# Optimization experiments

Measured on AMD Instinct MI355X. Metric: run time of the kernel, lower is better.

The kernel has to match this reference:

```python
"""Hybrid streaming-encoder trunk: 4 interleaved single-mixer layers with sandwich RMSNorm.

Layer i uses token mixer (i mod 2):
  mixer A (even layers): chunked gMLP spatial gating unit. Within blocks of 128 positions,
      u * (W_s v + b_s) with a learned 128x128 position-mixing matrix per head group, masked
      block-lower-triangular at CHUNK granularity (chunk-causal).
  mixer B (odd layers): multi-scale causal pooling mixer (PoolFormer style). Four channel
      groups take the trailing mean over 2/4/8/16 positions minus the token itself
      (cumulative-sum form), then a per-group linear map and a per-channel scale.
Each mixer branch is widened Mamba-block style: the single input projection also produces a
SiLU gate path of the branch width that multiplies the branch output before the single output
projection. There is no separate channel mixer.
Each layer: x <- x + RMSNorm_post(Mixer(RMSNorm_pre(x))).

Inputs:  x (BATCH, SEQ, D_MODEL) float32 plus per-layer parameters.
Output:  (BATCH, SEQ, D_MODEL).
"""
import jax, jax.numpy as jnp
from jax import lax

D_MODEL = 1024
BATCH = 8
SEQ = 4096
DEPTH = 4

CHUNK = 64
N_MIXERS = 2
EXPAND = 2
BRANCH = EXPAND * D_MODEL
GMLP_BLOCK = 128
A_GROUPS = 8
A_GROUP_DIM = BRANCH // A_GROUPS
POOL_WINDOWS = (2, 4, 8, 16)
B_GROUPS = len(POOL_WINDOWS)
B_GROUP_DIM = BRANCH // B_GROUPS
N_A = (DEPTH + 1) // 2
N_B = DEPTH // 2
EPS = 1e-6


def rms_norm(x, g):
    xf = x.astype(jnp.float32)
    y = xf * lax.rsqrt(jnp.mean(xf * xf, axis=-1, keepdims=True) + EPS)
    return (y * g.astype(jnp.float32)).astype(x.dtype)


def layer_norm(x, g, b):
    xf = x.astype(jnp.float32)
    mu = jnp.mean(xf, axis=-1, keepdims=True)
    xc = xf - mu
    y = xc * lax.rsqrt(jnp.mean(xc * xc, axis=-1, keepdims=True) + EPS)
    return (y * g.astype(jnp.float32) + b.astype(jnp.float32)).astype(x.dtype)


def spatial_mask():
    p = jnp.arange(GMLP_BLOCK)
    return (p[None, :] // CHUNK) <= (p[:, None] // CHUNK)


def gmlp_mixer(h, w_in, ln_g, ln_b, w_s, b_s, w_out):
    B, S, _ = h.shape
    proj = h @ w_in
    u, v, z = jnp.split(proj, 3, axis=-1)
    u = jax.nn.gelu(u)
    v = layer_norm(jax.nn.gelu(v), ln_g, ln_b)
    vb = v.reshape(B, S // GMLP_BLOCK, GMLP_BLOCK, A_GROUPS, A_GROUP_DIM)
    w = jnp.where(spatial_mask()[None], w_s, jnp.zeros_like(w_s))
    mixed = jnp.einsum('gpq,bnqgc->bnpgc', w, vb)
    mixed = mixed + jnp.transpose(b_s)[None, None, :, :, None]
    mixed = mixed.reshape(B, S, BRANCH)
    y = u * mixed * jax.nn.silu(z)
    return y @ w_out


def pool_mixer(h, w_in, w_grp, scale, w_out):
    B, S, _ = h.shape
    proj = h @ w_in
    xb, z = jnp.split(proj, 2, axis=-1)
    xf = xb.astype(jnp.float32)
    cs = jnp.concatenate([jnp.zeros((B, 1, BRANCH), jnp.float32),
                          jnp.cumsum(xf, axis=1)], axis=1)
    upper = cs[:, 1:]
    t1 = jnp.arange(1, S + 1, dtype=jnp.int32)
    outs = []
    for gi, win in enumerate(POOL_WINDOWS):
        sl = slice(gi * B_GROUP_DIM, (gi + 1) * B_GROUP_DIM)
        lower = jnp.pad(cs[:, :S + 1 - win, sl], ((0, 0), (win - 1, 0), (0, 0)))
        count = jnp.minimum(t1, win).astype(jnp.float32)[None, :, None]
        pooled = (upper[:, :, sl] - lower) / count - xf[:, :, sl]
        outs.append(jnp.einsum('bsc,cd->bsd', pooled.astype(xb.dtype), w_grp[gi]))
    mixed = jnp.concatenate(outs, axis=-1) * scale
    y = mixed * jax.nn.silu(z)
    return y @ w_out


def setup_inputs(seed: int = 0) -> dict:
    key = jax.random.key(seed)
    ks = jax.random.split(key, 16)
    f32 = jnp.float32
    nrm = lambda k, shape, s: jax.random.normal(k, shape, f32) * s
    return {
        "x": nrm(ks[0], (BATCH, SEQ, D_MODEL), 1.0),
        "norm_pre": 1.0 + nrm(ks[1], (DEPTH, D_MODEL), 0.05),
        "norm_post": 1.0 + nrm(ks[2], (DEPTH, D_MODEL), 0.05),
        "a_w_in": nrm(ks[3], (N_A, D_MODEL, 3 * BRANCH), D_MODEL ** -0.5),
        "a_ln_g": 1.0 + nrm(ks[4], (N_A, BRANCH), 0.05),
        "a_ln_b": nrm(ks[5], (N_A, BRANCH), 0.02),
        "a_w_s": nrm(ks[6], (N_A, A_GROUPS, GMLP_BLOCK, GMLP_BLOCK), GMLP_BLOCK ** -0.5),
        "a_b_s": 1.0 + nrm(ks[7], (N_A, A_GROUPS, GMLP_BLOCK), 0.05),
        "a_w_out": nrm(ks[8], (N_A, BRANCH, D_MODEL), BRANCH ** -0.5),
        "b_w_in": nrm(ks[9], (N_B, D_MODEL, 2 * BRANCH), D_MODEL ** -0.5),
        "b_w_grp": nrm(ks[10], (N_B, B_GROUPS, B_GROUP_DIM, B_GROUP_DIM), B_GROUP_DIM ** -0.5),
        "b_scale": 1.0 + nrm(ks[11], (N_B, BRANCH), 0.1),
        "b_w_out": nrm(ks[12], (N_B, BRANCH, D_MODEL), BRANCH ** -0.5),
    }


def reference(x, norm_pre, norm_post, a_w_in, a_ln_g, a_ln_b, a_w_s, a_b_s, a_w_out,
              b_w_in, b_w_grp, b_scale, b_w_out):
    for i in range(DEPTH):
        h = rms_norm(x, norm_pre[i])
        j = i // N_MIXERS
        if i % N_MIXERS == 0:
            out = gmlp_mixer(h, a_w_in[j], a_ln_g[j], a_ln_b[j], a_w_s[j], a_b_s[j], a_w_out[j])
        else:
            out = pool_mixer(h, b_w_in[j], b_w_grp[j], b_scale[j], b_w_out[j])
        x = x + rms_norm(out, norm_post[i])
    return x
```

## Files before the change

### kernel.hip

```cpp
#include <hip/hip_runtime.h>
#include <hip/hip_cooperative_groups.h>
#include <cstdio>
#include <cstdint>
namespace cg = cooperative_groups;

#define LAS __attribute__((address_space(3)))
typedef unsigned short bf16_t;
typedef short bf16x8 __attribute__((ext_vector_type(8)));
typedef float f32x4 __attribute__((ext_vector_type(4)));
typedef float f32x2 __attribute__((ext_vector_type(2)));
typedef unsigned u32x4 __attribute__((ext_vector_type(4)));
typedef unsigned u32x2 __attribute__((ext_vector_type(2)));

constexpr int DM = 1024, BATCH = 8, SEQ = 4096, DEPTH = 4, EB = 2048, MTOK = BATCH * SEQ;
constexpr float EPS = 1e-6f;
constexpr int NWAVES = 8, NTHREADS = 512;

constexpr size_t MiB = 1u << 20;
constexpr size_t WS_WA_IN = 0;
constexpr size_t WS_WA_OUT = 24 * MiB;
constexpr size_t WS_WB_IN = 32 * MiB;
constexpr size_t WS_WB_GRP = 48 * MiB;
constexpr size_t WS_WB_OUT = 52 * MiB;
constexpr size_t WS_WS = 60 * MiB;
constexpr size_t WS_H = 61 * MiB;
constexpr size_t WS_BUF0 = 125 * MiB;
constexpr size_t WS_BUF1 = 253 * MiB;
constexpr size_t WS_BUF2 = 381 * MiB;
constexpr size_t WS_END = 509 * MiB;

namespace pg8 {
constexpr int BM = 256, BK = 64, HALF = 128, HTB = HALF * BK * 2, STAGE_BYTES = 8 * HTB, NXCD = 8, WGM = 8;
__host__ __device__ __forceinline__ int lds_byte(int r, int c) { const int st = (r >> 4) * 2 + (c >> 5), rr = r & 15, cc = c & 31, ob = rr * 64 + cc * 2; return st * 1024 + (ob ^ (((ob >> 9) & 1) << 5)); }
__host__ __device__ __forceinline__ void stage_rc(int b, int& R, int& C) { const int st = b / 1024, sb = b % 1024, swz = sb ^ (((sb >> 9) & 1) << 5); R = (st >> 1) * 16 + swz / 64; C = (st & 1) * 32 + (swz % 64) / 2; }
__host__ __device__ __forceinline__ int perm32(int rho) { const int n = rho >> 4, i = rho & 15; return 8 * (i >> 2) + 4 * n + (i & 3); }

struct Unit { int pm, pn; };
struct Gemm { const bf16_t* A; const bf16_t* Bt; int M, N, K, lda, a_gdiv, a_goff; };

struct StaticOrder {
    int nM, nN, nwg, G, c;
    __host__ __device__ void init(int M, int N, int G_, int c_) { nM = M / BM; nN = N / BM; nwg = nM * nN; G = G_; c = c_; }
    __host__ __device__ bool next(int i, Unit& u) const {
        const long L = (long)i * G + c; if (L >= nwg) return false;
        int wgid = (int)L; { const int q = nwg / NXCD, r = nwg % NXCD, xcd = wgid % NXCD, off = wgid / NXCD; wgid = (xcd < r ? xcd * (q + 1) : r * (q + 1) + (xcd - r) * q) + off; }
        const int nig = WGM * nN, gid = wgid / nig, fm = gid * WGM, gsz = (nM - fm) < WGM ? (nM - fm) : WGM;
        u.pm = fm + ((wgid % nig) % gsz); u.pn = (wgid % nig) / gsz; return true;
    }
};

__device__ __forceinline__ unsigned cvt_pk_bf16(float lo, float hi) { unsigned r; asm volatile("v_cvt_pk_bf16_f32 %0, %1, %2" : "=v"(r) : "v"(lo), "v"(hi)); return r; }
__device__ __forceinline__ float bf_lo(unsigned w) { return __uint_as_float(w << 16); }
__device__ __forceinline__ float bf_hi(unsigned w) { return __uint_as_float(w & 0xffff0000u); }
__device__ __forceinline__ float gelu_f(float x) { const float a = x * (1.0f + 0.044715f * x * x) * (-2.0f * 0.7978845608028654f * 1.4426950408889634f); return x * __builtin_amdgcn_rcpf(1.0f + __builtin_amdgcn_exp2f(a)); }
__device__ __forceinline__ float silu_f(float x) { return x * __builtin_amdgcn_rcpf(1.0f + __builtin_amdgcn_exp2f(x * -1.4426950408889634f)); }
__device__ __forceinline__ f32x4 gelu4(f32x4 v) { return (f32x4){gelu_f(v[0]), gelu_f(v[1]), gelu_f(v[2]), gelu_f(v[3])}; }
__device__ __forceinline__ f32x4 silu4(f32x4 v) { return (f32x4){silu_f(v[0]), silu_f(v[1]), silu_f(v[2]), silu_f(v[3])}; }
__device__ __forceinline__ u32x4 pack8(f32x4 a, f32x4 b) { u32x4 w; w.x = cvt_pk_bf16(a[0], a[1]); w.y = cvt_pk_bf16(a[2], a[3]); w.z = cvt_pk_bf16(b[0], b[1]); w.w = cvt_pk_bf16(b[2], b[3]); return w; }

struct EpiA1 {
    static constexpr bool PERM = true;
    bf16_t* V; bf16_t* UZ; f32x2* stats;
    __device__ __forceinline__ void operator()(const f32x4 (&acc)[2][2][4][2], const Unit& u, int wr, int wc, int fr, int fq) const {
        const int row0 = u.pm * BM + wr * 64 + fr;
        if (u.pn < 8) {
            const int col0 = u.pn * BM + wc * 32 + 8 * fq;
#pragma unroll
            for (int ai = 0; ai < 2; ++ai)
#pragma unroll
                for (int m = 0; m < 4; ++m) {
                    const int row = row0 + ai * HALF + m * 16; float s1 = 0.f, s2 = 0.f;
#pragma unroll
                    for (int bj = 0; bj < 2; ++bj) {
                        const f32x4 v0 = gelu4(acc[ai][bj][m][0]), v1 = gelu4(acc[ai][bj][m][1]);
                        s1 += ((v0[0] + v0[1]) + (v0[2] + v0[3])) + ((v1[0] + v1[1]) + (v1[2] + v1[3]));
                        s2 += ((v0[0] * v0[0] + v0[1] * v0[1]) + (v0[2] * v0[2] + v0[3] * v0[3])) + ((v1[0] * v1[0] + v1[1] * v1[1]) + (v1[2] * v1[2] + v1[3] * v1[3]));
                        *(u32x4*)(V + (size_t)row * EB + col0 + bj * HALF) = pack8(v0, v1);
                    }
                    s1 += __shfl_xor(s1, 16); s1 += __shfl_xor(s1, 32); s2 += __shfl_xor(s2, 16); s2 += __shfl_xor(s2, 32);
                    if (fq == 0) stats[((size_t)row * 8 + u.pn) * 4 + wc] = (f32x2){s1, s2};
                }
        } else {
            const int col0 = (u.pn - 8) * HALF + wc * 32 + 8 * fq;
#pragma unroll
            for (int ai = 0; ai < 2; ++ai)
#pragma unroll
                for (int m = 0; m < 4; ++m) {
                    const int row = row0 + ai * HALF + m * 16;
                    const f32x4 v0 = gelu4(acc[ai][0][m][0]) * silu4(acc[ai][1][m][0]), v1 = gelu4(acc[ai][0][m][1]) * silu4(acc[ai][1][m][1]);
                    *(u32x4*)(UZ + (size_t)row * EB + col0) = pack8(v0, v1);
                }
        }
    }
};
struct EpiB1 {
    static constexpr bool PERM = true;
    bf16_t* XB; bf16_t* SZ;
    __device__ __forceinline__ void operator()(const f32x4 (&acc)[2][2][4][2], const Unit& u, int wr, int wc, int fr, int fq) const {
        const int row0 = u.pm * BM + wr * 64 + fr; const bool isz = u.pn >= 8;
        bf16_t* O = isz ? SZ : XB; const int col0 = (u.pn & 7) * BM + wc * 32 + 8 * fq;
#pragma unroll
        for (int ai = 0; ai < 2; ++ai)
#pragma unroll
            for (int m = 0; m < 4; ++m) {
                const int row = row0 + ai * HALF + m * 16;
#pragma unroll
                for (int bj = 0; bj < 2; ++bj) {
                    f32x4 v0 = acc[ai][bj][m][0], v1 = acc[ai][bj][m][1];
                    if (isz) { v0 = silu4(v0); v1 = silu4(v1); }
                    *(u32x4*)(O + (size_t)row * EB + col0 + bj * HALF) = pack8(v0, v1);
                }
            }
    }
};
struct EpiB2 {
    static constexpr bool PERM = true;
    bf16_t* Y; const float* scale;
    __device__ __forceinline__ void operator()(const f32x4 (&acc)[2][2][4][2], const Unit& u, int wr, int wc, int fr, int fq) const {
        const int row0 = u.pm * BM + wr * 64 + fr; const int col0 = u.pn * BM + wc * 32 + 8 * fq;
        f32x4 sc[2][2];
#pragma unroll
        for (int bj = 0; bj < 2; ++bj) { sc[bj][0] = *(const f32x4*)(scale + col0 + bj * HALF); sc[bj][1] = *(const f32x4*)(scale + col0 + bj * HALF + 4); }
#pragma unroll
        for (int ai = 0; ai < 2; ++ai)
#pragma unroll
            for (int m = 0; m < 4; ++m) {
                const int row = row0 + ai * HALF + m * 16;
#pragma unroll
                for (int bj = 0; bj < 2; ++bj) {
                    u32x4* p = (u32x4*)(Y + (size_t)row * EB + col0 + bj * HALF); const u32x4 z = *p;
                    f32x4 v0 = acc[ai][bj][m][0] * sc[bj][0], v1 = acc[ai][bj][m][1] * sc[bj][1];
                    v0 = v0 * (f32x4){bf_lo(z.x), bf_hi(z.x), bf_lo(z.y), bf_hi(z.y)}; v1 = v1 * (f32x4){bf_lo(z.z), bf_hi(z.z), bf_lo(z.w), bf_hi(z.w)};
                    *p = pack8(v0, v1);
                }
            }
    }
};
struct EpiF32 {
    static constexpr bool PERM = false;
    float* C;
    __device__ __forceinline__ void operator()(const f32x4 (&acc)[2][2][4][2], const Unit& u, int wr, int wc, int fr, int fq) const {
        const int row0 = u.pm * BM + wr * 64 + fr, col0 = u.pn * BM + wc * 32 + 4 * fq;
#pragma unroll
        for (int ai = 0; ai < 2; ++ai)
#pragma unroll
            for (int m = 0; m < 4; ++m) { float* rowp = C + (size_t)(row0 + ai * HALF + m * 16) * DM + col0;
#pragma unroll
                for (int bj = 0; bj < 2; ++bj)
#pragma unroll
                    for (int n = 0; n < 2; ++n) *(f32x4*)(rowp + bj * HALF + n * 16) = acc[ai][bj][m][n]; }
    }
};

template <class Epi, bool ALIGN_EPI = true>
__device__ __forceinline__ void gemm_phase(LAS unsigned char* lds, const Gemm g, const StaticOrder& S, const Epi& E) {
    int tid = threadIdx.x; asm volatile("" : "+v"(tid));
    const int wid = __builtin_amdgcn_readfirstlane(tid >> 6), lane = tid & 63, wr = wid >> 2, wc = wid & 3, fr = lane & 15, fq = lane >> 4;
    const int K = g.K, nt = K / BK, lda = g.lda;
    unsigned voffA[2], voffB[2];
#pragma unroll
    for (int i = 0; i < 2; ++i) { int R, C; stage_rc(tid * 16 + i * 8192, R, C); const int Rb = Epi::PERM ? ((R & ~31) + perm32(R & 31)) : R;
        voffA[i] = (unsigned)(R * lda + C) * 2u; voffB[i] = (unsigned)(Rb * K + C) * 2u; }
    const size_t kstep = (size_t)(BK * 2);
    const size_t hstepA = (size_t)HALF * lda * 2, hstepB = (size_t)HALF * K * 2;
    const unsigned ldsw = (unsigned)wid * 1024u;
    const int aoff = lds_byte(wr * 64 + fr, fq * 8), boff = lds_byte(wc * 32 + fr, fq * 8);
#define PG8_APTR(u) ((const char*)g.A + ((size_t)(u).pm * BM * lda + (size_t)(g.a_gdiv ? ((u).pn / g.a_gdiv) * g.a_goff : 0)) * 2)
#define PG8_BPTR(u) ((const char*)g.Bt + (size_t)(u).pn * BM * K * 2)
#define PG8_SA(b, h) (((b) * 2 + (h)) * HTB)
#define PG8_SB(b, h) ((4 + (b) * 2 + (h)) * HTB)
#define PG8_STAGE(bufoff, gbase, voff) do { _Pragma("unroll") for (int _i = 0; _i < 2; ++_i) \
        __builtin_amdgcn_global_load_lds((const unsigned*)((const char*)(gbase) + (voff)[_i]), (LAS unsigned*)(lds + (bufoff) + ldsw + _i * 8192), 16, 0, 0); } while (0)
#define PG8_LDA(dst, b, h) do { _Pragma("unroll") for (int m = 0; m < 4; ++m) _Pragma("unroll") for (int k = 0; k < 2; ++k) dst[m][k] = *(const LAS bf16x8*)(lds + PG8_SA(b, h) + aoff + m * 2048 + k * 1024); } while (0)
#define PG8_LDB(dst, b, h) do { _Pragma("unroll") for (int n = 0; n < 2; ++n) _Pragma("unroll") for (int k = 0; k < 2; ++k) dst[n][k] = *(const LAS bf16x8*)(lds + PG8_SB(b, h) + boff + n * 2048 + k * 1024); } while (0)
#define PG8_MMA(ai, bj, At, Bt) do { __builtin_amdgcn_s_setprio(1); _Pragma("unroll") for (int m = 0; m < 4; ++m) _Pragma("unroll") for (int n = 0; n < 2; ++n) _Pragma("unroll") for (int k = 0; k < 2; ++k) \
        acc[ai][bj][m][n] = __builtin_amdgcn_mfma_f32_16x16x32_bf16(Bt[n][k], At[m][k], acc[ai][bj][m][n], 0, 0, 0); __builtin_amdgcn_s_setprio(0); } while (0)
#define PG8_WAIT_V(n) asm volatile("s_waitcnt vmcnt(" #n ")" ::: "memory")
#define PG8_WAIT_L(n) asm volatile("s_waitcnt lgkmcnt(" #n ")" ::: "memory")
#define PG8_BAR __builtin_amdgcn_s_barrier()
#define PG8_SCHED __builtin_amdgcn_sched_barrier(0)
    Unit cur, nxt; int ui = 0;
    if (!S.next(0, cur)) return;
    f32x4 acc[2][2][4][2];
#pragma unroll
    for (int a = 0; a < 2; ++a)
#pragma unroll
        for (int b = 0; b < 2; ++b)
#pragma unroll
            for (int m = 0; m < 4; ++m)
#pragma unroll
                for (int n = 0; n < 2; ++n) acc[a][b][m][n] = (f32x4){0.f, 0.f, 0.f, 0.f};
    bf16x8 At[4][2], B0[2][2], B1[2][2];
    const char* cA = PG8_APTR(cur); const char* cB = PG8_BPTR(cur);
    PG8_STAGE(PG8_SB(0, 0), cB, voffB); PG8_STAGE(PG8_SB(0, 1), cB + hstepB, voffB); PG8_STAGE(PG8_SA(0, 0), cA, voffA); PG8_STAGE(PG8_SA(0, 1), cA + hstepA, voffA);
    if (wr == 1) PG8_BAR;
    PG8_WAIT_V(2); PG8_BAR;
    PG8_STAGE(PG8_SB(1, 0), cB + kstep, voffB); PG8_STAGE(PG8_SA(1, 0), cA + kstep, voffA); PG8_STAGE(PG8_SB(1, 1), cB + hstepB + kstep, voffB);
    PG8_WAIT_V(6); PG8_BAR;
    for (;;) {
        const bool has_next = S.next(ui + 1, nxt);
        const char* nA = has_next ? PG8_APTR(nxt) : cA; const char* nB = has_next ? PG8_BPTR(nxt) : cB;
        for (int t = 0; t < nt; t += 2) {
            const bool last = (t == nt - 2);
            const char* a1 = cA + (size_t)(t + 1) * kstep;
            const char* a2 = last ? nA : cA + (size_t)(t + 2) * kstep; const char* b2 = last ? nB : cB + (size_t)(t + 2) * kstep;
            const char* a3 = a2 + kstep; const char* b3 = b2 + kstep;
            PG8_LDB(B0, 0, 0); PG8_LDB(B1, 0, 1); PG8_SCHED; PG8_LDA(At, 0, 0); PG8_STAGE(PG8_SA(1, 1), a1 + hstepA, voffA);
            PG8_WAIT_V(8); PG8_WAIT_L(0); PG8_BAR; PG8_MMA(0, 0, At, B0); PG8_MMA(0, 1, At, B1); PG8_BAR; PG8_SCHED;
            PG8_LDA(At, 0, 1); PG8_STAGE(PG8_SB(0, 0), b2, voffB); PG8_STAGE(PG8_SB(0, 1), b2 + hstepB, voffB); PG8_STAGE(PG8_SA(0, 0), a2, voffA);
            PG8_WAIT_V(8); PG8_WAIT_L(0); PG8_BAR; PG8_MMA(1, 0, At, B0); PG8_MMA(1, 1, At, B1); PG8_BAR; PG8_SCHED;
            PG8_LDB(B0, 1, 0); PG8_LDB(B1, 1, 1); PG8_SCHED; PG8_LDA(At, 1, 0); PG8_STAGE(PG8_SA(0, 1), a2 + hstepA, voffA);
            PG8_WAIT_V(8); PG8_WAIT_L(0); PG8_BAR; PG8_MMA(0, 0, At, B0); PG8_MMA(0, 1, At, B1); PG8_BAR; PG8_SCHED;
            PG8_LDA(At, 1, 1); PG8_STAGE(PG8_SB(1, 0), b3, voffB); PG8_STAGE(PG8_SB(1, 1), b3 + hstepB, voffB); PG8_STAGE(PG8_SA(1, 0), a3, voffA);
            PG8_WAIT_V(8); PG8_WAIT_L(0); PG8_BAR; PG8_MMA(1, 0, At, B0); PG8_MMA(1, 1, At, B1); PG8_BAR; PG8_SCHED;
        }
        if constexpr (ALIGN_EPI) { if (wr == 0) PG8_BAR; }
        E(acc, cur, wr, wc, fr, fq);
        if (!has_next) break;
#pragma unroll
        for (int a = 0; a < 2; ++a)
#pragma unroll
            for (int b = 0; b < 2; ++b)
#pragma unroll
                for (int m = 0; m < 4; ++m)
#pragma unroll
                    for (int n = 0; n < 2; ++n) acc[a][b][m][n] = (f32x4){0.f, 0.f, 0.f, 0.f};
        cur = nxt; cA = nA; cB = nB; ++ui;
        if constexpr (ALIGN_EPI) { if (wr == 1) PG8_BAR; }
    }
    PG8_WAIT_V(0);
    if constexpr (!ALIGN_EPI) { if (wr == 0) PG8_BAR; }
    PG8_BAR;
#undef PG8_APTR
#undef PG8_BPTR
#undef PG8_SA
#undef PG8_SB
#undef PG8_STAGE
#undef PG8_LDA
#undef PG8_LDB
#undef PG8_MMA
#undef PG8_WAIT_V
#undef PG8_WAIT_L
#undef PG8_BAR
#undef PG8_SCHED
}
}

__device__ __forceinline__ unsigned f2bf(float f) { unsigned u = __float_as_uint(f); return (u + 0x7fffu + ((u >> 16) & 1u)) >> 16; }
__device__ __forceinline__ float wave_sum(float v) {
#pragma unroll
    for (int o = 1; o < 64; o <<= 1) v += __shfl_xor(v, o);
    return v;
}

struct Params {
    const float* x; const float* norm_pre; const float* norm_post;
    const float* a_w_in; const float* a_ln_g; const float* a_ln_b; const float* a_w_s; const float* a_b_s; const float* a_w_out;
    const float* b_w_in; const float* b_w_grp; const float* b_scale; const float* b_w_out;
    float* out; unsigned char* ws;
};

typedef const __attribute__((address_space(4))) Params CParams;
__device__ __forceinline__ CParams* kparams() { CParams* kp = (CParams*)__builtin_amdgcn_kernarg_segment_ptr(); asm volatile("" : "+s"(kp)); return kp; }

__device__ __forceinline__ void transpose_item(const float* W, int ldw, int K, bf16_t* WT, int k0, int nsrc, int ndst, LAS float* scr, int lane) {
#pragma unroll 8
    for (int i = 0; i < 32; ++i) { const int kk = 2 * i + (lane >> 5); scr[kk * 33 + (lane & 31)] = W[(size_t)(k0 + kk) * ldw + nsrc + (lane & 31)]; }
    asm volatile("s_waitcnt lgkmcnt(0)" ::: "memory");
    const int c = lane & 7;
#pragma unroll
    for (int j = 0; j < 4; ++j) { const int n = (lane >> 3) + 8 * j; const LAS float* s = scr + (8 * c) * 33 + n;
        u32x4 o; o.x = pg8::cvt_pk_bf16(s[0 * 33], s[1 * 33]); o.y = pg8::cvt_pk_bf16(s[2 * 33], s[3 * 33]); o.z = pg8::cvt_pk_bf16(s[4 * 33], s[5 * 33]); o.w = pg8::cvt_pk_bf16(s[6 * 33], s[7 * 33]);
        *(u32x4*)(WT + (size_t)(ndst + n) * K + k0 + 8 * c) = o; }
    asm volatile("s_waitcnt lgkmcnt(0)" ::: "memory");
}

__device__ __forceinline__ int a_in_src_col(int n) { const int pn = n >> 8, r = n & 255; if (pn < 8) return 2048 + n; const int t = pn - 8; return r < 128 ? 128 * t + r : 4096 + 128 * t + (r - 128); }

__device__ __forceinline__ void p0_prologue(LAS unsigned char* lds, int bx, int G) {
    CParams* kp = kparams();
    struct { const float *x, *norm_pre, *a_w_in, *a_w_s, *a_w_out, *b_w_in, *b_w_grp, *b_w_out; unsigned char* ws; } P = {kp->x, kp->norm_pre, kp->a_w_in, kp->a_w_s, kp->a_w_out, kp->b_w_in, kp->b_w_grp, kp->b_w_out, kp->ws};
    int tid = threadIdx.x; asm volatile("" : "+v"(tid));
    const int lane = tid & 63, wave = __builtin_amdgcn_readfirstlane(tid >> 6), gw = bx * NWAVES + wave, NGW = G * NWAVES;
    LAS float* scr = (LAS float*)(lds + wave * 16384);
    unsigned char* ws = P.ws;
    constexpr int I_AIN = 16 * 192, I_AOUT = 32 * 32, I_BIN = 16 * 128, I_BGRP = 8 * 16, I_BOUT = 32 * 32;
    constexpr int NITEMS = 2 * I_AIN + 2 * I_AOUT + 2 * I_BIN + 8 * I_BGRP + 2 * I_BOUT;
    for (int it = gw; it < NITEMS; it += NGW) {
        int r = it;
        if (r < 2 * I_AIN) { const int j = r / I_AIN; r -= j * I_AIN; const int kb = r / 192, nb = r % 192;
            transpose_item(P.a_w_in + (size_t)j * 1024 * 6144, 6144, 1024, (bf16_t*)(ws + WS_WA_IN) + (size_t)j * 6144 * 1024, 64 * kb, a_in_src_col(32 * nb), 32 * nb, scr, lane); continue; }
        r -= 2 * I_AIN;
        if (r < 2 * I_AOUT) { const int j = r / I_AOUT; r -= j * I_AOUT; const int kb = r / 32, nb = r % 32;
            transpose_item(P.a_w_out + (size_t)j * 2048 * 1024, 1024, 2048, (bf16_t*)(ws + WS_WA_OUT) + (size_t)j * 1024 * 2048, 64 * kb, 32 * nb, 32 * nb, scr, lane); continue; }
        r -= 2 * I_AOUT;
        if (r < 2 * I_BIN) { const int j = r / I_BIN; r -= j * I_BIN; const int kb = r / 128, nb = r % 128;
            transpose_item(P.b_w_in + (size_t)j * 1024 * 4096, 4096, 1024, (bf16_t*)(ws + WS_WB_IN) + (size_t)j * 4096 * 1024, 64 * kb, 32 * nb, 32 * nb, scr, lane); continue; }
        r -= 2 * I_BIN;
        if (r < 8 * I_BGRP) { const int jg = r / I_BGRP; r -= jg * I_BGRP; const int kb = r / 16, nb = r % 16;
            transpose_item(P.b_w_grp + (size_t)jg * 512 * 512, 512, 512, (bf16_t*)(ws + WS_WB_GRP) + (size_t)jg * 512 * 512, 64 * kb, 32 * nb, 32 * nb, scr, lane); continue; }
        r -= 8 * I_BGRP;
        { const int j = r / I_BOUT; r -= j * I_BOUT; const int kb = r / 32, nb = r % 32;
            transpose_item(P.b_w_out + (size_t)j * 2048 * 1024, 1024, 2048, (bf16_t*)(ws + WS_WB_OUT) + (size_t)j * 1024 * 2048, 64 * kb, 32 * nb, 32 * nb, scr, lane); }
    }
    { bf16_t* wsb = (bf16_t*)(ws + WS_WS); const int gt = gw * 64 + lane, NT = NGW * 64;
      for (int i = gt; i < 2 * 8 * 128 * 128 / 4; i += NT) { const f32x4 v = *(const f32x4*)(P.a_w_s + (size_t)i * 4); const int q = (i * 4) & 127, p = ((i * 4) >> 7) & 127;
          const bool z = (p < 64) && (q >= 64); u32x2 o; o.x = z ? 0u : pg8::cvt_pk_bf16(v[0], v[1]); o.y = z ? 0u : pg8::cvt_pk_bf16(v[2], v[3]); *(u32x2*)(wsb + (size_t)i * 4) = o; } }
    { bf16_t* H = (bf16_t*)(ws + WS_H);
      f32x4 gp[4];
#pragma unroll
      for (int j = 0; j < 4; ++j) gp[j] = *((const f32x4*)P.norm_pre + lane + 64 * j);
      for (int m = gw; m < MTOK; m += NGW) {
          const f32x4* xr = (const f32x4*)(P.x + (size_t)m * DM) + lane; f32x4 v[4]; float s = 0.f;
#pragma unroll
          for (int j = 0; j < 4; ++j) { v[j] = xr[64 * j]; s += (v[j][0] * v[j][0] + v[j][1] * v[j][1]) + (v[j][2] * v[j][2] + v[j][3] * v[j][3]); }
          const float rstd = 1.0f / sqrtf(wave_sum(s) * (1.0f / DM) + EPS);
          u32x2* o = (u32x2*)(H + (size_t)m * DM) + lane;
#pragma unroll
          for (int j = 0; j < 4; ++j) { const f32x4 y = v[j] * rstd * gp[j]; u32x2 w; w.x = pg8::cvt_pk_bf16(y[0], y[1]); w.y = pg8::cvt_pk_bf16(y[2], y[3]); o[64 * j] = w; }
      } }
}

__device__ __forceinline__ void p4_norm_res(const float* O, const float* xin, float* xout, bf16_t* H, const float* g_post, const float* g_pre_next, int bx, int G) {
    int tid = threadIdx.x; asm volatile("" : "+v"(tid));
    const int lane = tid & 63, wave = __builtin_amdgcn_readfirstlane(tid >> 6), gw = bx * NWAVES + wave, NGW = G * NWAVES;
    f32x4 gq[4], gp[4];
#pragma unroll
    for (int j = 0; j < 4; ++j) { gq[j] = *((const f32x4*)g_post + lane + 64 * j); gp[j] = g_pre_next ? *((const f32x4*)g_pre_next + lane + 64 * j) : (f32x4){0.f, 0.f, 0.f, 0.f}; }
    for (int m = gw; m < MTOK; m += NGW) {
        const f32x4* orow = (const f32x4*)(O + (size_t)m * DM) + lane; const f32x4* xr = (const f32x4*)(xin + (size_t)m * DM) + lane;
        f32x4 o[4], xv[4]; float s = 0.f;
#pragma unroll
        for (int j = 0; j < 4; ++j) { o[j] = orow[64 * j]; xv[j] = xr[64 * j]; s += (o[j][0] * o[j][0] + o[j][1] * o[j][1]) + (o[j][2] * o[j][2] + o[j][3] * o[j][3]); }
        const float r1 = 1.0f / sqrtf(wave_sum(s) * (1.0f / DM) + EPS); float s2 = 0.f;
        f32x4* xo = (f32x4*)(xout + (size_t)m * DM) + lane;
#pragma unroll
        for (int j = 0; j < 4; ++j) { xv[j] = xv[j] + o[j] * r1 * gq[j]; xo[64 * j] = xv[j]; s2 += (xv[j][0] * xv[j][0] + xv[j][1] * xv[j][1]) + (xv[j][2] * xv[j][2] + xv[j][3] * xv[j][3]); }
        if (g_pre_next) {
            const float r2 = 1.0f / sqrtf(wave_sum(s2) * (1.0f / DM) + EPS);
            u32x2* ho = (u32x2*)(H + (size_t)m * DM) + lane;
#pragma unroll
            for (int j = 0; j < 4; ++j) { const f32x4 y = xv[j] * r2 * gp[j]; u32x2 w; w.x = pg8::cvt_pk_bf16(y[0], y[1]); w.y = pg8::cvt_pk_bf16(y[2], y[3]); ho[64 * j] = w; }
        }
    }
}

__device__ __forceinline__ void mix_phase(LAS unsigned char* lds, const bf16_t* V, bf16_t* UZ, const f32x2* stats, const bf16_t* WSb, const float* lng, const float* lnb, const float* bs, int G, int c) {
    constexpr int RS = 272;
    LAS unsigned char* VT = lds; LAS unsigned char* WL = lds + 256 * RS; LAS float* MU = (LAS float*)(lds + 384 * RS); LAS float* RD = MU + 128;
    int tid = threadIdx.x; asm volatile("" : "+v"(tid));
    const int wid = tid >> 6, lane = tid & 63, fr = lane & 15, fq = lane >> 4;
    for (int tile = c; tile < (MTOK / 128) * 8; tile += G) {
        const int nb = tile >> 3, g = tile & 7;
        if (tid < 128) {
            const f32x4* sp = (const f32x4*)(stats + (size_t)(nb * 128 + tid) * 32); float s1 = 0.f, s2 = 0.f;
#pragma unroll
            for (int i = 0; i < 16; ++i) { const f32x4 v = sp[i]; s1 += v[0] + v[2]; s2 += v[1] + v[3]; }
            const float mean = s1 * (1.0f / EB); const float var = s2 * (1.0f / EB) - mean * mean;
            MU[tid] = mean; RD[tid] = 1.0f / sqrtf(fmaxf(var, 0.f) + EPS);
        }
        for (int i = tid; i < 2048; i += NTHREADS) { const int p = i >> 4, ch = i & 15; *(LAS u32x4*)(WL + p * RS + ch * 16) = *(const u32x4*)(WSb + ((size_t)g * 128 + p) * 128 + ch * 8); }
        __syncthreads();
        {
            const int q = 16 * wid + (lane >> 2); const float mu = MU[q], rd = RD[q];
            const bf16_t* vrow = V + (size_t)(nb * 128 + q) * EB + g * 256;
#pragma unroll 2
            for (int i = 0; i < 8; ++i) {
                const int cc = (lane & 3) + 4 * i; const u32x4 raw = *(const u32x4*)(vrow + cc * 8);
                const f32x4 ga = *(const f32x4*)(lng + g * 256 + cc * 8), gb = *(const f32x4*)(lng + g * 256 + cc * 8 + 4), ba = *(const f32x4*)(lnb + g * 256 + cc * 8), bb = *(const f32x4*)(lnb + g * 256 + cc * 8 + 4);
                float val[8] = {pg8::bf_lo(raw.x), pg8::bf_hi(raw.x), pg8::bf_lo(raw.y), pg8::bf_hi(raw.y), pg8::bf_lo(raw.z), pg8::bf_hi(raw.z), pg8::bf_lo(raw.w), pg8::bf_hi(raw.w)};
#pragma unroll
                for (int e = 0; e < 8; ++e) { const float gg = e < 4 ? ga[e & 3] : gb[e & 3], bbv = e < 4 ? ba[e & 3] : bb[e & 3];
                    const float y = (val[e] - mu) * rd * gg + bbv; const int ch = cc * 8 + e; const int rho = (ch & ~31) + 16 * ((ch >> 2) & 1) + 4 * ((ch >> 3) & 3) + (ch & 3);
                    *(LAS unsigned short*)(VT + rho * RS + q * 2) = (unsigned short)f2bf(y); }
            }
        }
        __syncthreads();
        f32x4 acc[8][2];
#pragma unroll
        for (int m = 0; m < 8; ++m) { acc[m][0] = (f32x4){0.f, 0.f, 0.f, 0.f}; acc[m][1] = (f32x4){0.f, 0.f, 0.f, 0.f}; }
#pragma unroll
        for (int kk = 0; kk < 4; ++kk) {
            bf16x8 bfr[2];
#pragma unroll
            for (int n = 0; n < 2; ++n) bfr[n] = *(const LAS bf16x8*)(VT + (32 * wid + 16 * n + fr) * RS + (32 * kk + 8 * fq) * 2);
#pragma unroll
            for (int m = 0; m < 8; ++m) {
                if (m < 4 && kk >= 2) continue;
                const bf16x8 afr = *(const LAS bf16x8*)(WL + (16 * m + fr) * RS + (32 * kk + 8 * fq) * 2);
#pragma unroll
                for (int n = 0; n < 2; ++n) acc[m][n] = __builtin_amdgcn_mfma_f32_16x16x32_bf16(bfr[n], afr, acc[m][n], 0, 0, 0);
            }
        }
#pragma unroll
        for (int m = 0; m < 8; ++m) {
            const int p = 16 * m + fr; const float bias = bs[g * 128 + p];
            u32x4* ptr = (u32x4*)(UZ + (size_t)(nb * 128 + p) * EB + g * 256 + 32 * wid + 8 * fq); const u32x4 z = *ptr;
            const f32x4 v0 = (acc[m][0] + bias) * (f32x4){pg8::bf_lo(z.x), pg8::bf_hi(z.x), pg8::bf_lo(z.y), pg8::bf_hi(z.y)};
            const f32x4 v1 = (acc[m][1] + bias) * (f32x4){pg8::bf_lo(z.z), pg8::bf_hi(z.z), pg8::bf_lo(z.w), pg8::bf_hi(z.w)};
            *ptr = pg8::pack8(v0, v1);
        }
        __syncthreads();
    }
}

__device__ __forceinline__ void pool_phase(const bf16_t* XB, bf16_t* XP, int bx, int G) {
    constexpr int RUN = 32;
    int tid = threadIdx.x; asm volatile("" : "+v"(tid));
    const int gtid = bx * NTHREADS + tid, nthreads = G * NTHREADS;
    for (int item = gtid; item < (MTOK / RUN) * 256; item += nthreads) {
        const int r = item >> 8, cc = item & 255, gi = cc >> 6, w = 2 << gi;
        const int t0 = r * RUN, tt0 = t0 & (SEQ - 1);
        const bf16_t* xp = XB + (size_t)t0 * EB + cc * 8; bf16_t* op = XP + (size_t)t0 * EB + cc * 8;
        float sum[8];
#pragma unroll
        for (int e = 0; e < 8; ++e) sum[e] = 0.f;
        if (tt0 != 0) for (int s = 1; s < w; ++s) { const u32x4 v = *(const u32x4*)(xp - (size_t)s * EB);
            sum[0] += pg8::bf_lo(v.x); sum[1] += pg8::bf_hi(v.x); sum[2] += pg8::bf_lo(v.y); sum[3] += pg8::bf_hi(v.y); sum[4] += pg8::bf_lo(v.z); sum[5] += pg8::bf_hi(v.z); sum[6] += pg8::bf_lo(v.w); sum[7] += pg8::bf_hi(v.w); }
        for (int i = 0; i < RUN; ++i) {
            const int tt = tt0 + i; const u32x4 v = *(const u32x4*)(xp + (size_t)i * EB);
            const float xv[8] = {pg8::bf_lo(v.x), pg8::bf_hi(v.x), pg8::bf_lo(v.y), pg8::bf_hi(v.y), pg8::bf_lo(v.z), pg8::bf_hi(v.z), pg8::bf_lo(v.w), pg8::bf_hi(v.w)};
            const float inv = 1.0f / (float)(tt + 1 < w ? tt + 1 : w); float o[8];
#pragma unroll
            for (int e = 0; e < 8; ++e) { sum[e] += xv[e]; o[e] = sum[e] * inv - xv[e]; }
            u32x4 ov; ov.x = pg8::cvt_pk_bf16(o[0], o[1]); ov.y = pg8::cvt_pk_bf16(o[2], o[3]); ov.z = pg8::cvt_pk_bf16(o[4], o[5]); ov.w = pg8::cvt_pk_bf16(o[6], o[7]);
            *(u32x4*)(op + (size_t)i * EB) = ov;
            if (tt + 1 >= w) { const u32x4 d = *(const u32x4*)(xp + (size_t)(i - w + 1) * EB);
                sum[0] -= pg8::bf_lo(d.x); sum[1] -= pg8::bf_hi(d.x); sum[2] -= pg8::bf_lo(d.y); sum[3] -= pg8::bf_hi(d.y); sum[4] -= pg8::bf_lo(d.z); sum[5] -= pg8::bf_hi(d.z); sum[6] -= pg8::bf_lo(d.w); sum[7] -= pg8::bf_hi(d.w); }
        }
    }
}

constexpr int LDS_BYTES = 147456;


template <int L> __device__ __forceinline__ void run_layer(LAS unsigned char* lds, cg::grid_group& grid, const int bx, const int G) {
        const int j = L >> 1;
        if constexpr ((L & 1) == 0) {
            {
                CParams* kp = kparams(); unsigned char* ws = kp->ws;
                pg8::Gemm g{(const bf16_t*)(ws + WS_H), (const bf16_t*)(ws + WS_WA_IN) + (size_t)j * 6144 * 1024, MTOK, 6144, 1024, 1024, 0, 0};
                pg8::StaticOrder S; S.init(MTOK, 6144, G, bx);
                pg8::EpiA1 E{(bf16_t*)(ws + WS_BUF1), (bf16_t*)(ws + WS_BUF0), (f32x2*)(ws + WS_BUF2)};
                pg8::gemm_phase<pg8::EpiA1>(lds, g, S, E);
            }
            grid.sync();
            {
                CParams* kp = kparams(); unsigned char* ws = kp->ws;
                mix_phase(lds, (const bf16_t*)(ws + WS_BUF1), (bf16_t*)(ws + WS_BUF0), (const f32x2*)(ws + WS_BUF2), (const bf16_t*)(ws + WS_WS) + (size_t)j * 8 * 128 * 128, kp->a_ln_g + j * EB, kp->a_ln_b + j * EB, kp->a_b_s + j * 8 * 128, G, bx);
            }
            grid.sync();
            {
                CParams* kp = kparams(); unsigned char* ws = kp->ws;
                pg8::Gemm g{(const bf16_t*)(ws + WS_BUF0), (const bf16_t*)(ws + WS_WA_OUT) + (size_t)j * 1024 * 2048, MTOK, 1024, 2048, 2048, 0, 0};
                pg8::StaticOrder S; S.init(MTOK, 1024, G, bx);
                pg8::EpiF32 E{(float*)(ws + WS_BUF1)};
                pg8::gemm_phase<pg8::EpiF32>(lds, g, S, E);
            }
            grid.sync();
        } else {
            {
                CParams* kp = kparams(); unsigned char* ws = kp->ws;
                pg8::Gemm g{(const bf16_t*)(ws + WS_H), (const bf16_t*)(ws + WS_WB_IN) + (size_t)j * 4096 * 1024, MTOK, 4096, 1024, 1024, 0, 0};
                pg8::StaticOrder S; S.init(MTOK, 4096, G, bx);
                pg8::EpiB1 E{(bf16_t*)(ws + WS_BUF1), (bf16_t*)(ws + WS_BUF0)};
                pg8::gemm_phase<pg8::EpiB1>(lds, g, S, E);
            }
            grid.sync();
            { CParams* kp = kparams(); unsigned char* ws = kp->ws; pool_phase((const bf16_t*)(ws + WS_BUF1), (bf16_t*)(ws + WS_BUF2), bx, G); }
            grid.sync();
            {
                CParams* kp = kparams(); unsigned char* ws = kp->ws;
                pg8::Gemm g{(const bf16_t*)(ws + WS_BUF2), (const bf16_t*)(ws + WS_WB_GRP) + (size_t)j * 2048 * 512, MTOK, 2048, 512, 2048, 2, 512};
                pg8::StaticOrder S; S.init(MTOK, 2048, G, bx);
                pg8::EpiB2 E{(bf16_t*)(ws + WS_BUF0), kp->b_scale + j * EB};
                pg8::gemm_phase<pg8::EpiB2>(lds, g, S, E);
            }
            grid.sync();
            {
                CParams* kp = kparams(); unsigned char* ws = kp->ws;
                pg8::Gemm g{(const bf16_t*)(ws + WS_BUF0), (const bf16_t*)(ws + WS_WB_OUT) + (size_t)j * 1024 * 2048, MTOK, 1024, 2048, 2048, 0, 0};
                pg8::StaticOrder S; S.init(MTOK, 1024, G, bx);
                pg8::EpiF32 E{(float*)(ws + WS_BUF1)};
                pg8::gemm_phase<pg8::EpiF32>(lds, g, S, E);
            }
            grid.sync();
        }
        {
            CParams* kp = kparams(); unsigned char* ws = kp->ws;
            p4_norm_res((const float*)(ws + WS_BUF1), L == 0 ? kp->x : (const float*)kp->out, kp->out, (bf16_t*)(ws + WS_H), kp->norm_post + L * DM, L + 1 < DEPTH ? kp->norm_pre + (L + 1) * DM : nullptr, bx, G);
        }
        if (L + 1 < DEPTH) grid.sync();
}

__global__ void __launch_bounds__(NTHREADS, 2) trunk_fwd(Params Pin) {
    extern __shared__ __attribute__((aligned(16))) unsigned char lds_raw[];
    LAS unsigned char* lds = (LAS unsigned char*)lds_raw;
    cg::grid_group grid = cg::this_grid();
    const int G = gridDim.x, bx = blockIdx.x;

    p0_prologue(lds, bx, G);
    grid.sync();
    run_layer<0>(lds, grid, bx, G);
    run_layer<1>(lds, grid, bx, G);
    run_layer<2>(lds, grid, bx, G);
    run_layer<3>(lds, grid, bx, G);
}

extern "C" void kernel_launch(void* const* d_in, const int* in_sizes, int n_in, void* d_out, int out_size, void* d_ws, size_t ws_size, hipStream_t stream) {
    static int grid_blocks = 0;
    if (grid_blocks == 0) {
        if (n_in != 13 || ws_size < WS_END) { fprintf(stderr, "kernel_launch: unexpected n_in %d / ws_size %zu (need %zu)\n", n_in, ws_size, (size_t)WS_END); grid_blocks = -1; return; }
        int dev = 0, cus = 0, per_cu = 0;
        hipGetDevice(&dev); hipDeviceGetAttribute(&cus, hipDeviceAttributeMultiprocessorCount, dev);
        hipFuncSetAttribute((const void*)trunk_fwd, hipFuncAttributeMaxDynamicSharedMemorySize, LDS_BYTES);
        hipOccupancyMaxActiveBlocksPerMultiprocessor(&per_cu, (const void*)trunk_fwd, NTHREADS, LDS_BYTES);
        if (per_cu < 1) { fprintf(stderr, "kernel_launch: occupancy query says %d blocks per CU\n", per_cu); per_cu = 1; }
        (void)hipGetLastError();
        grid_blocks = cus * per_cu;
    }
    if (grid_blocks < 0) return;
    Params p{};
    p.x = (const float*)d_in[0]; p.norm_pre = (const float*)d_in[1]; p.norm_post = (const float*)d_in[2];
    p.a_w_in = (const float*)d_in[3]; p.a_ln_g = (const float*)d_in[4]; p.a_ln_b = (const float*)d_in[5]; p.a_w_s = (const float*)d_in[6]; p.a_b_s = (const float*)d_in[7]; p.a_w_out = (const float*)d_in[8];
    p.b_w_in = (const float*)d_in[9]; p.b_w_grp = (const float*)d_in[10]; p.b_scale = (const float*)d_in[11]; p.b_w_out = (const float*)d_in[12];
    p.out = (float*)d_out; p.ws = (unsigned char*)d_ws;
    void* args[] = {&p};
    hipError_t e = hipLaunchCooperativeKernel((const void*)trunk_fwd, dim3(grid_blocks), dim3(NTHREADS), args, LDS_BYTES, stream);
    if (e != hipSuccess) fprintf(stderr, "cooperative launch failed: %s (grid %d)\n", hipGetErrorString(e), grid_blocks);
}
```

Before: 3.236 ms.

## Replace cooperative grid syncs with hierarchical per-XCD atomic barrier

Replaces the cooperative-groups grid.sync between phases with a custom two-level barrier. Blocks first arrive on a per-XCD counter, and one leader per XCD then arrives on a top-level counter. Membership counts are discovered once and cached in LDS. The goal is to cut cross-die atomic traffic and barrier latency across the roughly dozen phase boundaries. It adds spin loops with timeouts, a control region in the workspace, and reliance on the LDS slot not being overwritten by the phases.

```diff
diff --git a/kernel.hip b/kernel.hip
--- a/kernel.hip
+++ b/kernel.hip
@@ -27,7 +27,8 @@
 constexpr size_t WS_BUF0 = 125 * MiB;
 constexpr size_t WS_BUF1 = 253 * MiB;
 constexpr size_t WS_BUF2 = 381 * MiB;
-constexpr size_t WS_END = 509 * MiB;
+constexpr size_t WS_CTL = 509 * MiB;
+constexpr size_t WS_END = 510 * MiB;
 
 namespace pg8 {
 constexpr int BM = 256, BK = 64, HALF = 128, HTB = HALF * BK * 2, STAGE_BYTES = 8 * HTB, NXCD = 8, WGM = 8;
@@ -431,10 +432,72 @@
     }
 }
 
+#define XB_TMO      128
+#define XB_XCNT(j)  (256  + 64 * (j))
+#define XB_XSUB(j)  (1280 + 64 * (j))
+#define XB_XGEN(j)  (2304 + 64 * (j))
+#define XB_TOP      3328
+#define XB_TOPGEN   3392
+#define XCD_BAR_WORDS 3456
+#define XB_SPIN_CAP (1u << 18)
+__device__ __forceinline__ unsigned xb_ld(unsigned* p)              { return __hip_atomic_load(p, __ATOMIC_RELAXED, __HIP_MEMORY_SCOPE_AGENT); }
+__device__ __forceinline__ unsigned xb_add(unsigned* p, unsigned v) { return __hip_atomic_fetch_add(p, v, __ATOMIC_RELAXED, __HIP_MEMORY_SCOPE_AGENT); }
+__device__ __forceinline__ unsigned xb_xcc_id() { return (unsigned)__builtin_amdgcn_s_getreg((3 << 11) | 20) & 0xFu; }
+#define XB_SPIN(cond, bar) do { unsigned _sp = 0; while (cond) { __builtin_amdgcn_s_sleep(1); \
+    if ((++_sp & 255u) == 0u) { if (xb_ld(&(bar)[XB_TMO])) break; if (_sp > XB_SPIN_CAP) { atomicAdd(&(bar)[XB_TMO], 1u); break; } } } } while (0)
+struct XcdBarrier { unsigned* bar; unsigned x; volatile LAS unsigned* st; };
+__device__ __forceinline__ XcdBarrier xcd_barrier_post(unsigned* bar, volatile LAS unsigned* st) {
+    XcdBarrier b; b.bar = bar; b.x = xb_xcc_id(); b.st = st;
+    if (threadIdx.x == 0) (void)xb_add(&bar[XB_XCNT(b.x)], 1u);
+    return b;
+}
+__device__ __forceinline__ void xcd_barrier_complete(unsigned* bar, unsigned x, unsigned& nloc, unsigned& nx) {
+    const unsigned G = gridDim.x * gridDim.y * gridDim.z;
+    unsigned sum, cnt, mine, sp = 0u;
+    for (;;) {
+        sum = 0u; cnt = 0u; mine = 0u;
+#pragma unroll
+        for (unsigned j = 0; j < 16; ++j) { const unsigned c = xb_ld(&bar[XB_XCNT(j)]); sum += c; cnt += (c > 0u) ? 1u : 0u; mine = (j == x) ? c : mine; }
+        if (sum == G) break;
+        __builtin_amdgcn_s_sleep(1);
+        if ((++sp & 255u) == 0u) { if (xb_ld(&bar[XB_TMO])) break; if (sp > XB_SPIN_CAP) { atomicAdd(&bar[XB_TMO], 1u); break; } }
+    }
+    nloc = mine > 0u ? mine : 1u; nx = cnt > 0u ? cnt : 1u;
+}
+__device__ __forceinline__ void xcd_barrier(const XcdBarrier& b) {
+    asm volatile("s_waitcnt vmcnt(0)" ::: "memory");
+    __syncthreads();
+    if (threadIdx.x == 0) {
+        unsigned* bar = b.bar;
+        __builtin_amdgcn_s_waitcnt(0);
+        unsigned nloc = b.st[0], nx = b.st[1];
+        if (nloc == 0u) { xcd_barrier_complete(bar, b.x, nloc, nx); b.st[0] = nloc; b.st[1] = nx; }
+        const unsigned old = xb_add(&bar[XB_XSUB(b.x)], 1u);
+        const unsigned gen = old / nloc;
+        if (old + 1u == (gen + 1u) * nloc) {
+            __builtin_amdgcn_fence(__ATOMIC_RELEASE, "agent");
+            asm volatile("s_waitcnt vmcnt(0)" ::: "memory");
+            const unsigned og = xb_add(&bar[XB_TOP], 1u);
+            const unsigned tg = og / nx;
+            if (og + 1u == (tg + 1u) * nx) xb_add(&bar[XB_TOPGEN], 1u);
+            else XB_SPIN(xb_ld(&bar[XB_TOPGEN]) == tg, bar);
+            __builtin_amdgcn_fence(__ATOMIC_ACQUIRE, "agent");
+            xb_add(&bar[XB_XGEN(b.x)], 1u);
+            asm volatile("s_waitcnt vmcnt(0)" ::: "memory");
+        } else {
+            XB_SPIN(xb_ld(&bar[XB_XGEN(b.x)]) == gen, bar);
+            __builtin_amdgcn_fence(__ATOMIC_ACQUIRE, "agent");
+            asm volatile("s_waitcnt vmcnt(0)" ::: "memory");
+        }
+    }
+    __syncthreads();
+}
+
 constexpr int LDS_BYTES = 147456;
-
-
-template <int L> __device__ __forceinline__ void run_layer(LAS unsigned char* lds, cg::grid_group& grid, const int bx, const int G) {
+constexpr int LDS_BARST = LDS_BYTES - 64;
+
+
+template <int L> __device__ __forceinline__ void run_layer(LAS unsigned char* lds, const XcdBarrier& xbar, const int bx, const int G) {
         const int j = L >> 1;
         if constexpr ((L & 1) == 0) {
             {
@@ -444,12 +507,12 @@
                 pg8::EpiA1 E{(bf16_t*)(ws + WS_BUF1), (bf16_t*)(ws + WS_BUF0), (f32x2*)(ws + WS_BUF2)};
                 pg8::gemm_phase<pg8::EpiA1>(lds, g, S, E);
             }
-            grid.sync();
+            xcd_barrier(xbar);
             {
                 CParams* kp = kparams(); unsigned char* ws = kp->ws;
                 mix_phase(lds, (const bf16_t*)(ws + WS_BUF1), (bf16_t*)(ws + WS_BUF0), (const f32x2*)(ws + WS_BUF2), (const bf16_t*)(ws + WS_WS) + (size_t)j * 8 * 128 * 128, kp->a_ln_g + j * EB, kp->a_ln_b + j * EB, kp->a_b_s + j * 8 * 128, G, bx);
             }
-            grid.sync();
+            xcd_barrier(xbar);
             {
                 CParams* kp = kparams(); unsigned char* ws = kp->ws;
                 pg8::Gemm g{(const bf16_t*)(ws + WS_BUF0), (const bf16_t*)(ws + WS_WA_OUT) + (size_t)j * 1024 * 2048, MTOK, 1024, 2048, 2048, 0, 0};
@@ -457,7 +520,7 @@
                 pg8::EpiF32 E{(float*)(ws + WS_BUF1)};
                 pg8::gemm_phase<pg8::EpiF32>(lds, g, S, E);
             }
-            grid.sync();
+            xcd_barrier(xbar);
         } else {
             {
                 CParams* kp = kparams(); unsigned char* ws = kp->ws;
@@ -466,9 +529,9 @@
                 pg8::EpiB1 E{(bf16_t*)(ws + WS_BUF1), (bf16_t*)(ws + WS_BUF0)};
                 pg8::gemm_phase<pg8::EpiB1>(lds, g, S, E);
             }
-            grid.sync();
+            xcd_barrier(xbar);
             { CParams* kp = kparams(); unsigned char* ws = kp->ws; pool_phase((const bf16_t*)(ws + WS_BUF1), (bf16_t*)(ws + WS_BUF2), bx, G); }
-            grid.sync();
+            xcd_barrier(xbar);
             {
                 CParams* kp = kparams(); unsigned char* ws = kp->ws;
                 pg8::Gemm g{(const bf16_t*)(ws + WS_BUF2), (const bf16_t*)(ws + WS_WB_GRP) + (size_t)j * 2048 * 512, MTOK, 2048, 512, 2048, 2, 512};
@@ -476,7 +539,7 @@
                 pg8::EpiB2 E{(bf16_t*)(ws + WS_BUF0), kp->b_scale + j * EB};
                 pg8::gemm_phase<pg8::EpiB2>(lds, g, S, E);
             }
-            grid.sync();
+            xcd_barrier(xbar);
             {
                 CParams* kp = kparams(); unsigned char* ws = kp->ws;
                 pg8::Gemm g{(const bf16_t*)(ws + WS_BUF0), (const bf16_t*)(ws + WS_WB_OUT) + (size_t)j * 1024 * 2048, MTOK, 1024, 2048, 2048, 0, 0};
@@ -484,13 +547,13 @@
                 pg8::EpiF32 E{(float*)(ws + WS_BUF1)};
                 pg8::gemm_phase<pg8::EpiF32>(lds, g, S, E);
             }
-            grid.sync();
+            xcd_barrier(xbar);
         }
         {
             CParams* kp = kparams(); unsigned char* ws = kp->ws;
             p4_norm_res((const float*)(ws + WS_BUF1), L == 0 ? kp->x : (const float*)kp->out, kp->out, (bf16_t*)(ws + WS_H), kp->norm_post + L * DM, L + 1 < DEPTH ? kp->norm_pre + (L + 1) * DM : nullptr, bx, G);
         }
-        if (L + 1 < DEPTH) grid.sync();
+        if (L + 1 < DEPTH) xcd_barrier(xbar);
 }
 
 __global__ void __launch_bounds__(NTHREADS, 2) trunk_fwd(Params Pin) {
@@ -498,13 +561,19 @@
     LAS unsigned char* lds = (LAS unsigned char*)lds_raw;
     cg::grid_group grid = cg::this_grid();
     const int G = gridDim.x, bx = blockIdx.x;
-
+    unsigned* ctl;
+    {
+        CParams* kp = kparams(); ctl = (unsigned*)(kp->ws + WS_CTL);
+        if (bx == 0) for (int i = threadIdx.x; i < 4096; i += NTHREADS) __hip_atomic_store(ctl + i, 0u, __ATOMIC_RELAXED, __HIP_MEMORY_SCOPE_AGENT);
+        if (threadIdx.x < 2) ((volatile LAS unsigned*)(lds + LDS_BARST))[threadIdx.x] = 0u;
+    }
     p0_prologue(lds, bx, G);
     grid.sync();
-    run_layer<0>(lds, grid, bx, G);
-    run_layer<1>(lds, grid, bx, G);
-    run_layer<2>(lds, grid, bx, G);
-    run_layer<3>(lds, grid, bx, G);
+    const XcdBarrier xbar = xcd_barrier_post(ctl, (volatile LAS unsigned*)(lds + LDS_BARST));
+    run_layer<0>(lds, xbar, bx, G);
+    run_layer<1>(lds, xbar, bx, G);
+    run_layer<2>(lds, xbar, bx, G);
+    run_layer<3>(lds, xbar, bx, G);
 }
 
 extern "C" void kernel_launch(void* const* d_in, const int* in_sizes, int n_in, void* d_out, int out_size, void* d_ws, size_t ws_size, hipStream_t stream) {
```

New measurement: 2.904 ms. 10.3% less time.
